# Performance work log

Hardware: AMD Instinct MI355X
Metric: run time of the kernel (lower is better)

The kernel has to match this reference:

```python
import math
import jax, jax.numpy as jnp
from jax import lax
import numpy as np


D_MODEL = 1024
BATCH = 2
SEQ = 8192
DEPTH = 2

N_META = 16
CHUNK = 128
PAD = CHUNK
ROPE_THETA = 10000.0
EPS = 1e-6
LB_FLOOR = 1e-30
RET_HEADS = 4
RET_DK = 128
RET_DV = 256
HG_HEADS = 8
HG_DK = 128
HG_DV = 128
DA_HEADS = 8
DA_DH = 64
DA_DV = 2 * DA_DH
N_BRANCH = 3
BRANCH_WIDTH = 1024
D_FF = 2816
CONV_W = 3
Q_BLOCK = 128
MASK_VALUE = -1e30
RET_QK_W = RET_HEADS * RET_DK
RET_V_W = RET_HEADS * RET_DV
HG_K_W = HG_HEADS * HG_DK
HG_V_W = HG_HEADS * HG_DV
DA_QK_W = DA_HEADS * 2 * DA_DH
DA_V_W = DA_HEADS * DA_DV
IN_SPLITS = (RET_QK_W, RET_QK_W, RET_V_W, RET_V_W, HG_K_W, HG_K_W, HG_V_W, HG_V_W, DA_QK_W, DA_QK_W, DA_V_W, N_BRANCH * D_MODEL)
IN_WIDTH = sum(IN_SPLITS)
F32 = jnp.float32


def _rms(x):
    xf = x.astype(F32)
    return xf * lax.rsqrt(jnp.mean(xf * xf, axis=-1, keepdims=True) + EPS)


def rms_norm(x, g):
    return (_rms(x) * g.astype(F32)).astype(x.dtype)


def rope(x, pos):
    d = x.shape[-1]
    inv = ROPE_THETA ** (-jnp.arange(0, d, 2, dtype=F32) / d)
    ang = pos.astype(F32)[:, None] * inv[None, :]
    cos = jnp.cos(ang)[None, :, None, :]
    sin = jnp.sin(ang)[None, :, None, :]
    x1, x2 = jnp.split(x, 2, axis=-1)
    return jnp.concatenate([x1 * cos - x2 * sin, x2 * cos + x1 * sin], axis=-1)


def to_chunks(x):
    b, l = x.shape[:2]
    return jnp.swapaxes(x.reshape((b, l // CHUNK, CHUNK) + x.shape[2:]), 0, 1)


def from_chunks(x):
    n, b = x.shape[:2]
    return jnp.swapaxes(x, 0, 1).reshape((b, n * CHUNK) + x.shape[3:])


def retention(q, k, v, gate, valid, pos):
    b = q.shape[0]
    q = rope(q, pos)
    k = jnp.where(valid[None, :, None, None], rope(k, pos) * RET_DK ** -0.5, 0.0)
    log_g = jnp.log1p(-jnp.exp2(-5.0 - jnp.arange(RET_HEADS, dtype=F32)))
    idx = jnp.arange(CHUNK, dtype=F32)
    gap = idx[:, None] - idx[None, :]
    intra = jnp.where(gap >= 0, jnp.exp(log_g[:, None, None] * jnp.maximum(gap, 0.0)), 0.0)
    q_dec = jnp.exp(log_g[:, None] * (idx[None, :] + 1.0))
    k_dec = jnp.exp(log_g[:, None] * (CHUNK - 1.0 - idx[None, :]))
    c_dec = jnp.exp(log_g * CHUNK)[None, :, None, None]

    def step(state, xs):
        qc, kc, vc = xs
        s = jnp.einsum('bqhd,bkhd->bhqk', qc, kc) * intra[None]
        o = jnp.einsum('bhqk,bkhe->bqhe', s, vc) + jnp.einsum('bqhd,hq,bhde->bqhe', qc, q_dec, state)
        state = c_dec * state + jnp.einsum('bkhd,hk,bkhe->bhde', kc, k_dec, vc)
        return state, o

    s0 = jnp.zeros((b, RET_HEADS, RET_DK, RET_DV), F32)
    _, o = lax.scan(step, s0, (to_chunks(q), to_chunks(k), to_chunks(v)))
    o = _rms(from_chunks(o)) * jax.nn.silu(gate)
    return o.reshape(b, -1, RET_V_W)


def hgrn2(q, f_logit, inp, gate, lb, valid):
    b = q.shape[0]
    lbh = lb.reshape(HG_HEADS, HG_DK)
    log_f = jnp.logaddexp(jnp.log(jnp.maximum(lbh, LB_FLOOR)), jnp.log1p(-lbh) + jax.nn.log_sigmoid(f_logit))
    k = (1.0 - lbh) * jax.nn.sigmoid(-f_logit)
    v = jnp.where(valid[None, :, None, None], inp, 0.0)
    causal = jnp.tril(jnp.ones((CHUNK, CHUNK), bool))[None, :, :, None, None]

    def step(state, xs):
        qc, kc, vc, lfc = xs
        cb = jnp.cumsum(lfc, axis=1)
        rel = cb[:, :, None] - cb[:, None, :]
        dec = jnp.where(causal, jnp.exp(jnp.where(causal, rel, 0.0)), 0.0)
        a = jnp.einsum('bqhd,bkhd,bqkhd->bhqk', qc, kc, dec)
        o = jnp.einsum('bhqk,bkhe->bqhe', a, vc) + jnp.einsum('bqhd,bhde->bqhe', qc * jnp.exp(cb), state)
        c_end = cb[:, -1]
        state = jnp.exp(c_end)[..., None] * state + jnp.einsum('bkhd,bkhe->bhde', kc * jnp.exp(c_end[:, None] - cb), vc)
        return state, o

    s0 = jnp.zeros((b, HG_HEADS, HG_DK, HG_DV), F32)
    _, o = lax.scan(step, s0, (to_chunks(q), to_chunks(k), to_chunks(v), to_chunks(log_f)))
    o = _rms(from_chunks(o)) * jax.nn.silu(gate)
    return o.reshape(b, -1, HG_V_W)


def diff_attention(q, k, v, lam_p, subln_g, lambda_init, valid, pos):
    b, l = q.shape[:2]
    lp = lam_p.astype(F32)
    lam = jnp.exp(jnp.sum(lp[0] * lp[1])) - jnp.exp(jnp.sum(lp[2] * lp[3])) + lambda_init
    q = rope(q.reshape(b, l, 2 * DA_HEADS, DA_DH), pos).reshape(b, l, DA_HEADS, 2, DA_DH) * DA_DH ** -0.5
    k = rope(k.reshape(b, l, 2 * DA_HEADS, DA_DH), pos).reshape(b, l, DA_HEADS, 2, DA_DH)
    n_blk = l // Q_BLOCK
    q_blocks = jnp.swapaxes(q.reshape(b, n_blk, Q_BLOCK, DA_HEADS, 2, DA_DH), 0, 1)
    key_pos = jnp.arange(l)

    def block(args):
        qb, bi = args
        s = jnp.einsum('bqhmd,bkhmd->bhmqk', qb, k)
        q_pos = bi * Q_BLOCK + jnp.arange(Q_BLOCK)
        allowed = (key_pos[None, :] <= q_pos[:, None]) & valid[None, :]
        p = jax.nn.softmax(jnp.where(allowed, s, MASK_VALUE), axis=-1)
        w = p[:, :, 0] - lam * p[:, :, 1]
        return jnp.einsum('bhqk,bkhe->bqhe', w, v)

    o = lax.map(block, (q_blocks, jnp.arange(n_blk)))
    o = jnp.swapaxes(o, 0, 1).reshape(b, l, DA_HEADS, DA_DV)
    o = _rms(o) * subln_g.astype(F32) * (1.0 - lambda_init)
    return o.reshape(b, l, DA_V_W)


def mixer(hn, w_in, w_branch, w_out, lb, lam_p, subln_g, lambda_init, valid, pos):
    b, l, _ = hn.shape
    proj = (hn @ w_in).astype(F32)
    offs = [int(o) for o in np.cumsum(IN_SPLITS)[:-1]]
    rq, rk, rv, rg, hq, hf, hi, hg, dq, dk, dv, mg = jnp.split(proj, offs, axis=-1)
    o_ret = retention(rq.reshape(b, l, RET_HEADS, RET_DK), rk.reshape(b, l, RET_HEADS, RET_DK),
                      rv.reshape(b, l, RET_HEADS, RET_DV), rg.reshape(b, l, RET_HEADS, RET_DV), valid, pos)
    o_hg = hgrn2(hq.reshape(b, l, HG_HEADS, HG_DK), hf.reshape(b, l, HG_HEADS, HG_DK),
                 hi.reshape(b, l, HG_HEADS, HG_DV), hg.reshape(b, l, HG_HEADS, HG_DV), lb, valid)
    o_da = diff_attention(dq.reshape(b, l, DA_HEADS, 2, DA_DH), dk.reshape(b, l, DA_HEADS, 2, DA_DH),
                          dv.reshape(b, l, DA_HEADS, DA_DV), lam_p, subln_g, lambda_init, valid, pos)
    branches = jnp.stack([o_ret, o_hg, o_da], axis=2)
    y_b = jnp.einsum('blnc,ncd->blnd', branches, w_branch.astype(F32))
    gates = jax.nn.sigmoid(mg.reshape(b, l, N_BRANCH, D_MODEL))
    y = jnp.sum(gates * y_b, axis=2)
    return y.astype(hn.dtype) @ w_out


def conv_ffn(hn, w_ffn_in, conv_w, conv_b, w_ffn_out, valid):
    l = hn.shape[1]
    u = jnp.where(valid[None, :, None], hn @ w_ffn_in, 0.0)
    up = jnp.pad(u, ((0, 0), (CONV_W - 1, 0), (0, 0)))
    c = conv_b + sum(conv_w[j] * up[:, j:j + l] for j in range(CONV_W))
    gate, val = jnp.split(c, 2, axis=-1)
    return (jax.nn.silu(gate) * val) @ w_ffn_out


def setup_inputs(seed: int = 0) -> dict:
    key = jax.random.key(seed)
    ks = jax.random.split(key, 16)

    def nrm(k, shape, scale):
        return jax.random.normal(k, shape, F32) * scale

    return {
        'x': nrm(ks[0], (BATCH, SEQ, D_MODEL), 1.0),
        'meta': nrm(ks[1], (N_META, D_MODEL), 1.0),
        'norm_mix_g': 1.0 + nrm(ks[2], (DEPTH, D_MODEL), 0.02),
        'w_in': nrm(ks[3], (DEPTH, D_MODEL, IN_WIDTH), D_MODEL ** -0.5),
        'w_branch': nrm(ks[4], (DEPTH, N_BRANCH, BRANCH_WIDTH, D_MODEL), BRANCH_WIDTH ** -0.5),
        'w_out': nrm(ks[5], (DEPTH, D_MODEL, D_MODEL), D_MODEL ** -0.5),
        'hg_lb': nrm(ks[6], (DEPTH, HG_K_W), 0.1),
        'da_lambda': nrm(ks[7], (DEPTH, 4, DA_DH), 0.1),
        'da_subln_g': 1.0 + nrm(ks[8], (DEPTH, DA_DV), 0.02),
        'norm_ffn_g': 1.0 + nrm(ks[9], (DEPTH, D_MODEL), 0.02),
        'w_ffn_in': nrm(ks[10], (DEPTH, D_MODEL, 2 * D_FF), D_MODEL ** -0.5),
        'ffn_conv_w': nrm(ks[11], (DEPTH, CONV_W, 2 * D_FF), CONV_W ** -0.5),
        'ffn_conv_b': nrm(ks[12], (DEPTH, 2 * D_FF), 0.01),
        'w_ffn_out': nrm(ks[13], (DEPTH, D_FF, D_MODEL), D_FF ** -0.5),
        'norm_final_g': 1.0 + nrm(ks[14], (D_MODEL,), 0.02),
    }


def reference(x, meta, norm_mix_g, w_in, w_branch, w_out, hg_lb, da_lambda, da_subln_g,
              norm_ffn_g, w_ffn_in, ffn_conv_w, ffn_conv_b, w_ffn_out, norm_final_g):
    b, s, d = x.shape
    l = PAD + s
    h = jnp.concatenate([jnp.zeros((b, PAD - N_META, d), x.dtype),
                         jnp.broadcast_to(meta[None].astype(x.dtype), (b, N_META, d)), x], axis=1)
    t = jnp.arange(l)
    valid = t >= PAD - N_META
    pos = t - (PAD - N_META)
    lb_soft = jax.nn.softmax(hg_lb.astype(F32), axis=0)
    lbs = jnp.cumsum(lb_soft, axis=0) - lb_soft[0]
    for li in range(DEPTH):
        lambda_init = 0.8 - 0.6 * math.exp(-0.3 * li)
        h = h + mixer(rms_norm(h, norm_mix_g[li]), w_in[li], w_branch[li], w_out[li], lbs[li],
                      da_lambda[li], da_subln_g[li], lambda_init, valid, pos)
        h = h + conv_ffn(rms_norm(h, norm_ffn_g[li]), w_ffn_in[li], ffn_conv_w[li], ffn_conv_b[li],
                         w_ffn_out[li], valid)
    h = rms_norm(h, norm_final_g)
    return h[:, PAD:]
```

## Files before the change

### kernel.hip

```cpp
#include <hip/hip_runtime.h>
#include <hip/hip_cooperative_groups.h>
#include <cstdio>
#include <cstdint>
namespace cg = cooperative_groups;

typedef unsigned short bf16_t;
typedef __attribute__((ext_vector_type(8))) short bf16x8;
typedef __attribute__((ext_vector_type(4))) short bf16x4;
typedef __attribute__((ext_vector_type(4))) float f32x4;
typedef __attribute__((ext_vector_type(4))) unsigned u32x4;

#define DEV __device__ __forceinline__
#define MFMA(a, b, c) __builtin_amdgcn_mfma_f32_16x16x32_bf16(a, b, c, 0, 0, 0)

constexpr int LT = 8320;
constexpr int NCH = 65;
constexpr int NTHR = 512;
constexpr int LDS_BYTES = 144 * 1024;
constexpr int INW = 13312;
constexpr int DFF = 2816;

constexpr size_t SZ_ACT = (size_t)LT * 1024 * 2;
constexpr size_t OFF_WIN = 0;
constexpr size_t OFF_WB = OFF_WIN + (size_t)INW * 1024 * 2;
// ... 89 lines not shown
                  const bf16_t* __restrict__ Bt, int ldb, int K, bf16_t* lds) {
  constexpr int LS = 64, A_SZ = 128 * LS, B_SZ = BN * LS, NB = BN / 64;
  const int tid = get_tid(), lane = tid & 63, wave = tid >> 6, wm = wave >> 1, wn = wave & 1;
  const int lr = lane & 15, lg = lane >> 4;
  bf16_t* As = lds;
  bf16_t* Bs = lds + 2 * A_SZ;
  const int crow = tid >> 3, ckc = (tid & 7) * 8;
  const int cks = ((tid & 7) ^ ((crow >> 1) & 7)) * 8;
  const int sw0 = (lg ^ ((lr >> 1) & 7)) * 8, sw1 = sw0 ^ 32;
  const bf16_t* ga = A + (size_t)crow * lda + ckc;
  const bf16_t* gb = Bt + (size_t)crow * ldb + ckc;
  u32x4 ra0, ra1, rb0, rb1, rb2, rb3;
#define GLOAD(k0)                                                        \
  ra0 = *(const u32x4*)(ga + (k0));                                      \
  ra1 = *(const u32x4*)(ga + (size_t)64 * lda + (k0));                   \
  rb0 = *(const u32x4*)(gb + (k0));                                      \
  rb1 = *(const u32x4*)(gb + (size_t)64 * ldb + (k0));                   \
  if (NB == 4) {                                                         \
    rb2 = *(const u32x4*)(gb + (size_t)128 * ldb + (k0));                \
    rb3 = *(const u32x4*)(gb + (size_t)192 * ldb + (k0));                \
  }
#define LSTORE(buf)                                                      \
  *(u32x4*)(As + (buf) * A_SZ + crow * LS + cks) = ra0;                  \
  *(u32x4*)(As + (buf) * A_SZ + (crow + 64) * LS + cks) = ra1;           \
  *(u32x4*)(Bs + (buf) * B_SZ + crow * LS + cks) = rb0;                  \
  *(u32x4*)(Bs + (buf) * B_SZ + (crow + 64) * LS + cks) = rb1;           \
  if (NB == 4) {                                                         \
    *(u32x4*)(Bs + (buf) * B_SZ + (crow + 128) * LS + cks) = rb2;        \
    *(u32x4*)(Bs + (buf) * B_SZ + (crow + 192) * LS + cks) = rb3;        \
  }
  const int nk = K / 64;
  const int aoff = (wm * 32 + lr) * LS;
  const int boff = (wn * (BN / 2) + lr) * LS;
  GLOAD(0)
  __syncthreads();
  LSTORE(0)
  GLOAD(64)
  __syncthreads();
  for (int kt = 0; kt < nk; kt++) {
    const int cur = kt & 1;
    LSTORE(cur ^ 1)
    {
      const int kn = (kt + 2 < nk) ? kt + 2 : nk - 1;
      GLOAD(kn * 64)
    }
    __builtin_amdgcn_sched_barrier(0);
    gemm_compute<BN, TRANS>(acc, As + cur * A_SZ + aoff, Bs + cur * B_SZ + boff, sw0, sw1);
    __syncthreads();
  }
#undef GLOAD
#undef LSTORE
}

template <int BN>
DEV void gemm256_compute(f32x4 (&acc)[4][BN / 32], const bf16_t* as, const bf16_t* bs, int sw0, int sw1) {
  constexpr int LS = 64, NJ = BN / 32;
#pragma unroll
  for (int ks = 0; ks < 2; ks++) {
    const int sw = ks == 0 ? sw0 : sw1;
    bf16x8 a[4];
#pragma unroll
    for (int i = 0; i < 4; i++) a[i] = *(const bf16x8*)(as + i * 16 * LS + sw);
#pragma unroll
    for (int j = 0; j < NJ; j++) {
      bf16x8 bb = *(const bf16x8*)(bs + j * 16 * LS + sw);
#pragma unroll
      for (int i = 0; i < 4; i++) acc[i][j] = MFMA(bb, a[i], acc[i][j]);
    }
  }
}

template <int BN>
DEV void gemm256_acc(f32x4 (&acc)[4][BN / 32], const bf16_t* __restrict__ A, int lda, int m_valid,
                     const bf16_t* __restrict__ Bt, int ldb, int K, bf16_t* lds) {
  constexpr int LS = 64, A_SZ = 256 * LS, B_SZ = BN * LS, NB = BN / 64;
  const int tid = get_tid(), lane = tid & 63, wave = tid >> 6, wm = wave >> 1, wn = wave & 1;
  const int lr = lane & 15, lg = lane >> 4;
  bf16_t* As = lds;
  bf16_t* Bs = lds + 2 * A_SZ;
  const int crow = tid >> 3, ckc = (tid & 7) * 8;
  const int cks = ((tid & 7) ^ ((crow >> 1) & 7)) * 8;
  const int sw0 = (lg ^ ((lr >> 1) & 7)) * 8, sw1 = sw0 ^ 32;
  const bf16_t* ga0 = A + (size_t)min(crow, m_valid - 1) * lda + ckc;
  const bf16_t* ga1 = A + (size_t)min(crow + 64, m_valid - 1) * lda + ckc;
  const bf16_t* ga2 = A + (size_t)min(crow + 128, m_valid - 1) * lda + ckc;
  const bf16_t* ga3 = A + (size_t)min(crow + 192, m_valid - 1) * lda + ckc;
  const bf16_t* gb = Bt + (size_t)crow * ldb + ckc;
  u32x4 ra0, ra1, ra2, ra3, rb0, rb1, rb2, rb3;
#define GLOAD(k0)                                                        \
  ra0 = *(const u32x4*)(ga0 + (k0));                                     \
  ra1 = *(const u32x4*)(ga1 + (k0));                                     \
  ra2 = *(const u32x4*)(ga2 + (k0));                                     \
  ra3 = *(const u32x4*)(ga3 + (k0));                                     \
  rb0 = *(const u32x4*)(gb + (k0));                                      \
  rb1 = *(const u32x4*)(gb + (size_t)64 * ldb + (k0));                   \
  if (NB == 4) {                                                         \
    rb2 = *(const u32x4*)(gb + (size_t)128 * ldb + (k0));                \
    rb3 = *(const u32x4*)(gb + (size_t)192 * ldb + (k0));                \
  }
#define LSTORE(buf)                                                      \
  *(u32x4*)(As + (buf) * A_SZ + crow * LS + cks) = ra0;                  \
  *(u32x4*)(As + (buf) * A_SZ + (crow + 64) * LS + cks) = ra1;           \
  *(u32x4*)(As + (buf) * A_SZ + (crow + 128) * LS + cks) = ra2;          \
  *(u32x4*)(As + (buf) * A_SZ + (crow + 192) * LS + cks) = ra3;          \
  *(u32x4*)(Bs + (buf) * B_SZ + crow * LS + cks) = rb0;                  \
  *(u32x4*)(Bs + (buf) * B_SZ + (crow + 64) * LS + cks) = rb1;           \
  if (NB == 4) {                                                         \
    *(u32x4*)(Bs + (buf) * B_SZ + (crow + 128) * LS + cks) = rb2;        \
    *(u32x4*)(Bs + (buf) * B_SZ + (crow + 192) * LS + cks) = rb3;        \
  }
  const int nk = K / 64;
  const int aoff = (wm * 64 + lr) * LS;
  const int boff = (wn * (BN / 2) + lr) * LS;
  GLOAD(0)
  __syncthreads();
  LSTORE(0)
  GLOAD(64)
  __syncthreads();
  for (int kt = 0; kt < nk; kt++) {
    const int cur = kt & 1;
    LSTORE(cur ^ 1)
    {
      const int kn = (kt + 2 < nk) ? kt + 2 : nk - 1;
      GLOAD(kn * 64)
    }
    __builtin_amdgcn_sched_barrier(0);
    gemm256_compute<BN>(acc, As + cur * A_SZ + aoff, Bs + cur * B_SZ + boff, sw0, sw1);
    __syncthreads();
  }
#undef GLOAD
#undef LSTORE
}

DEV void tconv_tiles4(const float* __restrict__ src, int K, int N, bf16_t* __restrict__ dst, int idx0, int ntn, float* tile) {
  const int tid = get_tid();
  const int r = tid >> 4, c4 = (tid & 15) * 4;
  float4 v[4][2];
#pragma unroll
  for (int u = 0; u < 4; u++) {
    const int idx = idx0 + u, tk = idx / ntn, tn = idx - tk * ntn;
#pragma unroll
    for (int i = 0; i < 2; i++) v[u][i] = *(const float4*)(src + (size_t)(tk * 64 + r + i * 32) * N + tn * 64 + c4);
  }
  __syncthreads();
#pragma unroll
  for (int u = 0; u < 4; u++)
#pragma unroll
    for (int i = 0; i < 2; i++) {
      float* t = tile + u * (64 * 65) + (r + i * 32) * 65 + c4;
      t[0] = v[u][i].x; t[1] = v[u][i].y; t[2] = v[u][i].z; t[3] = v[u][i].w;
    }
  __syncthreads();
  const int n = tid >> 3, k8 = (tid & 7) * 8;
#pragma unroll
  for (int u = 0; u < 4; u++) {
    const int idx = idx0 + u, tk = idx / ntn, tn = idx - tk * ntn;
    const float* t = tile + u * (64 * 65);
    u32x4 o;
    o[0] = pack2(t[(k8 + 0) * 65 + n], t[(k8 + 1) * 65 + n]);
    o[1] = pack2(t[(k8 + 2) * 65 + n], t[(k8 + 3) * 65 + n]);
    o[2] = pack2(t[(k8 + 4) * 65 + n], t[(k8 + 5) * 65 + n]);
    o[3] = pack2(t[(k8 + 6) * 65 + n], t[(k8 + 7) * 65 + n]);
    *(u32x4*)(dst + (size_t)(tn * 64 + n) * K + tk * 64 + k8) = o;
  }
}

DEV void phase_convert(const Params& p, int layer, unsigned char* lds) {
  unsigned char* ws = p.ws;
  float* tile = (float*)lds;
  for (int g = get_bid(); g < 1616; g += gridDim.x) {
    const float* src; bf16_t* dst; int K, N, gi;
    if (g < 832) { gi = g; src = p.in[3] + (size_t)layer * 1024 * INW; K = 1024; N = INW; dst = (bf16_t*)(ws + OFF_WIN); }
    else if (g < 832 + 192) { gi = g - 832; const int br = gi >> 6; gi &= 63; src = p.in[4] + ((size_t)layer * 3 + br) * 1024 * 1024; K = 1024; N = 1024; dst = (bf16_t*)(ws + OFF_WB) + (size_t)br * 1024 * 1024; }
    else if (g < 1088) { gi = g - 1024; src = p.in[5] + (size_t)layer * 1024 * 1024; K = 1024; N = 1024; dst = (bf16_t*)(ws + OFF_WO); }
    else if (g < 1440) { gi = g - 1088; src = p.in[10] + (size_t)layer * 1024 * 5632; K = 1024; N = 5632; dst = (bf16_t*)(ws + OFF_WFI); }
    else { gi = g - 1440; src = p.in[13] + (size_t)layer * 2816 * 1024; K = 2816; N = 1024; dst = (bf16_t*)(ws + OFF_WFO); }
    tconv_tiles4(src, K, N, dst, gi * 4, N / 64, (float*)tile);
  }
}

// ... 38 lines not shown
    const double ad = (double)ang;
    const double n = rint(ad * 0.15915494309189535);
    const float rr = (float)(ad - n * 6.283185307179586);
    float2 cs; cs.x = __cosf(rr); cs.y = __sinf(rr);
    if (f < 64) R128[(size_t)t * 64 + f] = cs; else R64[(size_t)t * 32 + (f - 64)] = cs;
  }
}

DEV void phase_norm(const Params& p, int b, const float* __restrict__ g, bf16_t* __restrict__ dst) {
  const int lane = get_tid() & 63, wave = get_tid() >> 6;
  for (int row = get_bid() * 8 + wave; row < LT; row += gridDim.x * 8) {
    const float* src = hrow(p, b, row);
    float4 v[4]; float ss = 0.f;
#pragma unroll
    for (int k = 0; k < 4; k++) { v[k] = *(const float4*)(src + k * 256 + lane * 4); ss += v[k].x * v[k].x + v[k].y * v[k].y + v[k].z * v[k].z + v[k].w * v[k].w; }
#pragma unroll
    for (int o = 1; o < 64; o <<= 1) ss += shfl_xor_l(ss, o, lane);
    const float rs = rsqrtf(ss * (1.f / 1024.f) + 1e-6f);
#pragma unroll
    for (int k = 0; k < 4; k++) {
      float4 gg = *(const float4*)(g + k * 256 + lane * 4);
      uint2 o; o.x = pack2(v[k].x * rs * gg.x, v[k].y * rs * gg.y); o.y = pack2(v[k].z * rs * gg.z, v[k].w * rs * gg.w);
      *(uint2*)(dst + (size_t)row * 1024 + k * 256 + lane * 4) = o;
    }
  }
}

DEV void phase_final(const Params& p) {
  const float* g = p.in[14];
  const int lane = get_tid() & 63, wave = get_tid() >> 6;
  for (int row = get_bid() * 8 + wave; row < 2 * 8192; row += gridDim.x * 8) {
    const float* src = p.out + (size_t)row * 1024;
    float4 v[4]; float ss = 0.f;
#pragma unroll
    for (int k = 0; k < 4; k++) { v[k] = *(const float4*)(src + k * 256 + lane * 4); ss += v[k].x * v[k].x + v[k].y * v[k].y + v[k].z * v[k].z + v[k].w * v[k].w; }
#pragma unroll
    for (int o = 1; o < 64; o <<= 1) ss += shfl_xor_l(ss, o, lane);
    const float rs = rsqrtf(ss * (1.f / 1024.f) + 1e-6f);
#pragma unroll
    for (int k = 0; k < 4; k++) {
      float4 gg = *(const float4*)(g + k * 256 + lane * 4);
      float4 o = make_float4(v[k].x * rs * gg.x, v[k].y * rs * gg.y, v[k].z * rs * gg.z, v[k].w * rs * gg.w);
      *(float4*)(p.out + (size_t)row * 1024 + k * 256 + lane * 4) = o;
    }
  }
}

DEV void tile_map(int it, int MT, int NG, int& mt, int& nt) {
  const int ng = it / (MT * NG), rem = it - ng * (MT * NG);
  mt = rem / NG; nt = ng * NG + (rem - mt * NG);
}
DEV int vblock() { const int b = get_bid(), G = (int)gridDim.x; return ((G & 7) == 0) ? (b & 7) * (G >> 3) + (b >> 3) : b; }

DEV void phase_projA(const Params& p, int layer, int b, unsigned char* ldsraw) {
  unsigned char* ws = p.ws;
  bf16_t* lds = (bf16_t*)ldsraw;
  const bf16_t* HN = (const bf16_t*)(ws + OFF_HN) + (size_t)b * LT * 1024;
  const bf16_t* WIN = (const bf16_t*)(ws + OFF_WIN);
  const float2* R128 = (const float2*)(ws + OFF_R128);
  const float2* R64 = (const float2*)(ws + OFF_R64);
  for (int item = vblock(); item < 65 * 32; item += gridDim.x) {
    int nt, mt; tile_map(item, 65, 4, mt, nt);
    int n0, seg, segstart;
    if (nt < 8) { n0 = nt * 256; seg = nt < 2 ? 0 : (nt < 4 ? 1 : 2); segstart = seg == 0 ? 0 : (seg == 1 ? 512 : 1024); }
    else if (nt < 20) { n0 = 3072 + (nt - 8) * 256; seg = 3 + (nt - 8) / 4; segstart = 3072 + (seg - 3) * 1024; }
    else { n0 = 7168 + (nt - 20) * 256; seg = 6 + (nt - 20) / 4; segstart = 7168 + (seg - 6) * 1024; }
    const bf16_t* A = HN + (size_t)mt * 128 * 1024;
    const bf16_t* Bt = WIN + (size_t)n0 * 1024;
    f32x4 acc[2][8];
#pragma unroll
    for (int i = 0; i < 2; i++)
#pragma unroll
      for (int j = 0; j < 8; j++) acc[i][j] = (f32x4){0.f, 0.f, 0.f, 0.f};
    if (seg == 0 || seg == 3 || seg == 6 || seg == 7) {
      gemm_acc<256, false>(acc, A, 1024, Bt, 1024, 1024, lds);
      const int tid = get_tid(), lane = tid & 63, wave = tid >> 6, wm = wave >> 1, wn = wave & 1; const int lr = lane & 15, lg = lane >> 4; (void)tid; (void)lane; (void)wm; (void)wn; (void)lr; (void)lg;
      const int cw = (n0 - segstart) + wn * 128;
      bf16_t* dstb; int ld;
      if (seg == 0) { dstb = (bf16_t*)(ws + OFF_RQ); ld = 512; }
      else if (seg == 3) { dstb = (bf16_t*)(ws + OFF_HQ); ld = 1024; }
      else if (seg == 6) { dstb = (bf16_t*)(ws + OFF_DQ); ld = 1024; }
      else { dstb = (bf16_t*)(ws + OFF_DK); ld = 1024; }
#pragma unroll
      for (int i = 0; i < 2; i++) {
        const int t = mt * 128 + wm * 32 + i * 16 + lr;
        if (seg == 0) {
          const float2* tab = R128 + (size_t)t * 64;
#pragma unroll
          for (int j = 0; j < 4; j++)
#pragma unroll
            for (int r = 0; r < 4; r++) {
              float2 cs = tab[j * 16 + lg * 4 + r];
              float x1 = acc[i][j][r], x2 = acc[i][j + 4][r];
              acc[i][j][r] = x1 * cs.x - x2 * cs.y;
              acc[i][j + 4][r] = x2 * cs.x + x1 * cs.y;
            }
        } else if (seg == 6 || seg == 7) {
          const float2* tab = R64 + (size_t)t * 32;
          const float sc = (seg == 6) ? (0.125f * 1.4426950408889634f) : 1.f;
#pragma unroll
          for (int jq = 0; jq < 4; jq++) {
            const int j = (jq & 1) + (jq >> 1) * 4;
#pragma unroll
            for (int r = 0; r < 4; r++) {
              float2 cs = tab[(jq & 1) * 16 + lg * 4 + r];
              float x1 = acc[i][j][r], x2 = acc[i][j + 2][r];
              acc[i][j][r] = (x1 * cs.x - x2 * cs.y) * sc;
              acc[i][j + 2][r] = (x2 * cs.x + x1 * cs.y) * sc;
            }
          }
        }
        bf16_t* dst = dstb + (size_t)t * ld + cw;
#pragma unroll
        for (int j = 0; j < 8; j++) *(uint2*)(dst + j * 16 + lg * 4) = pack4(acc[i][j]);
      }
    } else {
      gemm_acc<256, true>(acc, A, 1024, Bt, 1024, 1024, lds);
      const int tid = get_tid(), lane = tid & 63, wave = tid >> 6, wm = wave >> 1, wn = wave & 1; const int lr = lane & 15, lg = lane >> 4; (void)tid; (void)lane; (void)wm; (void)wn; (void)lr; (void)lg;
      const int cw = (n0 - segstart) + wn * 128;
      if (seg == 1) {
        bf16_t* RK = (bf16_t*)(ws + OFF_RK);
        bf16_t* RKT = (bf16_t*)(ws + OFF_RKT);
        const int h = cw >> 7;
        const float l2g = log2f(1.f - ex2(-5.f - (float)h));
#pragma unroll
        for (int i = 0; i < 2; i++) {
          const int mb = wm * 32 + i * 16 + lg * 4;
#pragma unroll
          for (int j = 0; j < 4; j++)
#pragma unroll
            for (int r = 0; r < 4; r++) {
              const int t = mt * 128 + mb + r;
              float2 cs = R128[(size_t)t * 64 + j * 16 + lr];
              const float sc = (t >= 112) ? 0.08838834764831845f : 0.f;
              float x1 = acc[i][j][r], x2 = acc[i][j + 4][r];
              acc[i][j][r] = (x1 * cs.x - x2 * cs.y) * sc;
              acc[i][j + 4][r] = (x2 * cs.x + x1 * cs.y) * sc;
            }
#pragma unroll
          for (int j = 0; j < 8; j++) {
            const int col = cw + j * 16 + lr;
            f32x4 kd;
#pragma unroll
            for (int r = 0; r < 4; r++) {
              const int t = mt * 128 + mb + r;
              RK[(size_t)t * 512 + col] = f2bf(acc[i][j][r]);
              kd[r] = acc[i][j][r] * ex2(l2g * (float)(127 - (mb + r)));
            }
            *(uint2*)(RKT + (size_t)col * LT + mt * 128 + mb) = pack4(kd);
          }
        }
      } else if (seg == 2 || seg == 5 || seg == 8) {
        bf16_t* dT = (bf16_t*)(ws + (seg == 2 ? OFF_RVT : (seg == 5 ? OFF_HVT : OFF_DVT)));
#pragma unroll
        for (int i = 0; i < 2; i++) {
          const int mb = wm * 32 + i * 16 + lg * 4;
#pragma unroll
          for (int j = 0; j < 8; j++) {
            const int col = cw + j * 16 + lr;
            f32x4 v = acc[i][j];
            if (seg == 5) {
#pragma unroll
              for (int r = 0; r < 4; r++) if (mt * 128 + mb + r < 112) v[r] = 0.f;
            }
            *(uint2*)(dT + (size_t)col * LT + mt * 128 + mb) = pack4(v);
          }
        }
      } else {
        float* Lf = (float*)ldsraw;
        float* HCB = (float*)(ws + OFF_HCB);
        bf16_t* HK = (bf16_t*)(ws + OFF_HK);
        bf16_t* HKET = (bf16_t*)(ws + OFF_HKET);
        float* HDEC = (float*)(ws + OFF_HDEC);
        const float* lbp = p.in[6];
#pragma unroll
        for (int j = 0; j < 8; j++) {
          const int col = cw + j * 16 + lr;
          float lb = 0.f;
          if (layer == 1) lb = 1.f / (1.f + __expf(lbp[col] - lbp[1024 + col]));
#pragma unroll
          for (int i = 0; i < 2; i++)
#pragma unroll
            for (int r = 0; r < 4; r++) {
              const int m = wm * 32 + i * 16 + lg * 4 + r;
              const float z = acc[i][j][r];
              const float kk = (1.f - lb) / (1.f + __expf(z));
              const float lf = fmaxf(log1pf(-kk), -69.0776f);
              acc[i][j][r] = kk;
              Lf[m * 260 + wn * 128 + j * 16 + lr] = lf;
            }
        }
        __syncthreads();
        {
          const int colL = tid & 255, half = tid >> 8;
          float run = 0.f;
          for (int rr = 0; rr < 64; rr++) {
            float* q = &Lf[(half * 64 + rr) * 260 + colL];
            run += *q; *q = run;
          }
        }
        __syncthreads();
#pragma unroll
        for (int j = 0; j < 8; j++) {
          const int colL = wn * 128 + j * 16 + lr;
          const int col = cw + j * 16 + lr;
          const float ft = Lf[63 * 260 + colL];
          const float cend = Lf[127 * 260 + colL] + ft;
#pragma unroll
          for (int i = 0; i < 2; i++) {
            const int mb = wm * 32 + i * 16 + lg * 4;
            f32x4 ke;
#pragma unroll
            for (int r = 0; r < 4; r++) {
              const int m = mb + r;
              const int t = mt * 128 + m;
              const float cb = Lf[m * 260 + colL] + (m >= 64 ? ft : 0.f);
              HCB[(size_t)t * 1024 + col] = cb;
              HK[(size_t)t * 1024 + col] = f2bf(acc[i][j][r]);
              ke[r] = acc[i][j][r] * __expf(cend - cb);
              if (m == 127) HDEC[mt * 1024 + col] = __expf(cend);
            }
            *(uint2*)(HKET + (size_t)col * LT + mt * 128 + mb) = pack4(ke);
          }
        }
        __syncthreads();
      }
    }
  }
}

DEV void phase_U(const Params& p, unsigned char* ldsraw) {
  unsigned char* ws = p.ws;
  bf16_t* lds = (bf16_t*)ldsraw;
  for (int item = get_bid(); item < 1040; item += gridDim.x) {
    const bf16_t *A, *Bt; bf16_t* dst;
    if (item < 520) {
      const int h = item & 3, rest = item >> 2, mh = rest & 1, c = rest >> 1;
      A = (const bf16_t*)(ws + OFF_RVT) + (size_t)(h * 256 + mh * 128) * LT + c * 128;
      Bt = (const bf16_t*)(ws + OFF_RKT) + (size_t)(h * 128) * LT + c * 128;
      dst = (bf16_t*)(ws + OFF_STR) + ((size_t)(h * 65 + c) * 256 + mh * 128) * 128;
    } else {
      const int it = item - 520, h = it & 7, c = it >> 3;
      A = (const bf16_t*)(ws + OFF_HVT) + (size_t)(h * 128) * LT + c * 128;
      Bt = (const bf16_t*)(ws + OFF_HKET) + (size_t)(h * 128) * LT + c * 128;
      dst = (bf16_t*)(ws + OFF_STH) + ((size_t)(h * 65 + c) * 128) * 128;
    }
    f32x4 acc[2][4];
#pragma unroll
    for (int i = 0; i < 2; i++)
#pragma unroll
      for (int j = 0; j < 4; j++) acc[i][j] = (f32x4){0.f, 0.f, 0.f, 0.f};
    gemm_acc<128, false>(acc, A, LT, Bt, LT, 128, lds);
      const int tid = get_tid(), lane = tid & 63, wave = tid >> 6, wm = wave >> 1, wn = wave & 1; const int lr = lane & 15, lg = lane >> 4; (void)tid; (void)lane; (void)wm; (void)wn; (void)lr; (void)lg;
#pragma unroll
    for (int i = 0; i < 2; i++)
#pragma unroll
      for (int j = 0; j < 4; j++)
        *(uint2*)(dst + (size_t)(wm * 32 + i * 16 + lr) * 128 + wn * 64 + j * 16 + lg * 4) = pack4(acc[i][j]);
  }
}

DEV void phase_scan(const Params& p) {
  unsigned char* ws = p.ws;
  const float* HDEC = (const float*)(ws + OFF_HDEC);
  for (int task = get_bid() * NTHR + get_tid(); task < 65536; task += gridDim.x * NTHR) {
    bf16_t* base; size_t stride; int h, d4; bool hg;
    float dec0 = 0.f;
    if (task < 32768) {
      const int v = task; d4 = (v & 31) * 4; const int e = (v >> 5) & 255; h = v >> 13; hg = false;
      base = (bf16_t*)(ws + OFF_STR) + ((size_t)(h * 65) * 256 + e) * 128 + d4; stride = 256 * 128;
      dec0 = ex2(128.f * log2f(1.f - ex2(-5.f - (float)h)));
    } else {
      const int v = task - 32768; d4 = (v & 31) * 4; const int e = (v >> 5) & 127; h = v >> 12; hg = true;
      base = (bf16_t*)(ws + OFF_STH) + ((size_t)(h * 65) * 128 + e) * 128 + d4; stride = 128 * 128;
    }
    float c0 = 0.f, c1 = 0.f, c2 = 0.f, c3 = 0.f;
    for (int cg0 = 0; cg0 < 65; cg0 += 13) {
      uint2 u[13]; float4 dc[13];
#pragma unroll
// ... 70 lines not shown
    const int kb1 = qb > 0 ? 1 : 0;
    ALOAD(kb1)
  }
  __syncthreads();
  for (int kb = 0; kb <= qb; kb++) {
    const int cur = kb & 1;
    const bf16_t* kp = KV + cur * TS + lr * PS + grp * 64 + lg * 8;
    const bf16_t* vq = KV + 2 * TS + cur * TS + lr * PS + lg * 4;
    {
      bf16_t* sp = KV + (cur ^ 1) * TS + lrow * PS + lc8;
      ASTORE(sp)
    }
    __builtin_amdgcn_sched_barrier(0);
    f32x4 s[2][8];
    {
#pragma unroll
      for (int j = 0; j < 8; j++) {
        const bf16x8 kf0 = *(const bf16x8*)(kp + j * 16 * PS);
        const bf16x8 kf1 = *(const bf16x8*)(kp + j * 16 * PS + 32);
        s[0][j] = MFMA(kf0, a00, ((f32x4){0.f, 0.f, 0.f, 0.f}));
        s[1][j] = MFMA(kf0, a10, ((f32x4){0.f, 0.f, 0.f, 0.f}));
        s[0][j] = MFMA(kf1, a01, s[0][j]);
        s[1][j] = MFMA(kf1, a11, s[1][j]);
      }
    }
    __builtin_amdgcn_sched_barrier(0);
    {
      const int kbn = (kb + 2 <= qb) ? kb + 2 : qb;
      ALOAD(kbn)
    }
    __builtin_amdgcn_sched_barrier(0);
    if (kb == qb || kb == 0) {
#pragma unroll
      for (int i = 0; i < 2; i++)
#pragma unroll
        for (int j = 0; j < 8; j++)
#pragma unroll
          for (int r = 0; r < 4; r++) {
            const int key = kb * 128 + j * 16 + lg * 4 + r;
            if (key > qrow0 + 16 * i || key < 112) s[i][j][r] = -1e30f;
          }
    }
    float al[2];
#pragma unroll
    for (int i = 0; i < 2; i++) {
      float mx = -1e30f;
#pragma unroll
      for (int j = 0; j < 8; j++)
#pragma unroll
        for (int r = 0; r < 4; r++) mx = fmaxf(mx, s[i][j][r]);
      mx = fmaxf(mx, shfl_xor_l(mx, 16, lane));
      mx = fmaxf(mx, shfl_xor_l(mx, 32, lane));
      const float mold = i == 0 ? mrun0 : mrun1;
      const float mnew = fmaxf(mold, mx);
      al[i] = ex2(mold - mnew);
      float ps = 0.f;
#pragma unroll
      for (int j = 0; j < 8; j++)
#pragma unroll
        for (int r = 0; r < 4; r++) { const float pv = ex2(s[i][j][r] - mnew); s[i][j][r] = pv; ps += pv; }
      if (i == 0) { mrun0 = mnew; lrun0 = lrun0 * al[0] + ps; } else { mrun1 = mnew; lrun1 = lrun1 * al[1] + ps; }
    }
    if (__builtin_amdgcn_ballot_w64(al[0] != 1.f || al[1] != 1.f) != 0ull) {
#pragma unroll
      for (int i = 0; i < 2; i++) {
        float ao[4];
#pragma unroll
        for (int r = 0; r < 4; r++) ao[r] = shfl_l(al[i], lg * 4 + r);
#pragma unroll
        for (int je = 0; je < 8; je++)
#pragma unroll
          for (int r = 0; r < 4; r++) o[i][je][r] *= ao[r];
      }
    }
#pragma unroll
    for (int ks = 0; ks < 4; ks++) {
      union { u32x4 u; bf16x8 v; } pf0, pf1;
      pf0.u[0] = pack2(s[0][2 * ks][0], s[0][2 * ks][1]);
      pf0.u[1] = pack2(s[0][2 * ks][2], s[0][2 * ks][3]);
      pf0.u[2] = pack2(s[0][2 * ks + 1][0], s[0][2 * ks + 1][1]);
      pf0.u[3] = pack2(s[0][2 * ks + 1][2], s[0][2 * ks + 1][3]);
      pf1.u[0] = pack2(s[1][2 * ks][0], s[1][2 * ks][1]);
      pf1.u[1] = pack2(s[1][2 * ks][2], s[1][2 * ks][3]);
      pf1.u[2] = pack2(s[1][2 * ks + 1][0], s[1][2 * ks + 1][1]);
      pf1.u[3] = pack2(s[1][2 * ks + 1][2], s[1][2 * ks + 1][3]);
#pragma unroll
      for (int je = 0; je < 8; je++) {
        const bf16_t* vp = vq + je * 16 * PS + ks * 32;
        union { uint2 u[2]; bf16x8 v; } vf;
        vf.u[0] = *(const uint2*)vp;
        vf.u[1] = *(const uint2*)(vp + 16);
        o[0][je] = MFMA(pf0.v, vf.v, o[0][je]);
        o[1][je] = MFMA(pf1.v, vf.v, o[1][je]);
      }
    }
    __builtin_amdgcn_sched_barrier(0);
    __syncthreads();
  }
#undef ASTORE
#undef ALOAD
#pragma unroll
  for (int i = 0; i < 2; i++) {
    float l = i == 0 ? lrun0 : lrun1;
    l += shfl_xor_l(l, 16, lane);
    l += shfl_xor_l(l, 32, lane);
    const float inv = l > 0.f ? 1.f / l : 0.f;
#pragma unroll
// ... 759 lines not shown
```

Before: 5.249 ms.

## Use 256-row GEMM tiles for projection A and add lazy softmax rescaling

Projection A now handles most row blocks with 256x256 tiles (gemm256 gains a transposed variant) and falls back to 128-row tiles for the first block and the HGRN segment, whose cumulative-sum epilogue needs 128-row chunks. The epilogues move into templated helpers. This doubles reuse of each weight tile and cuts tile count, at the cost of more accumulator registers and a more complex schedule with two loops. The attention softmax also updates the running max only when it grows by more than 8, so the output rescale runs less often. This relies on the bounded growth of the exponentials staying within float range.

```diff
diff --git a/kernel.hip b/kernel.hip
--- a/kernel.hip
+++ b/kernel.hip
@@ -165,7 +165,7 @@
 #undef LSTORE
 }
 
-template <int BN>
+template <int BN, bool TRANS>
 DEV void gemm256_compute(f32x4 (&acc)[4][BN / 32], const bf16_t* as, const bf16_t* bs, int sw0, int sw1) {
   constexpr int LS = 64, NJ = BN / 32;
 #pragma unroll
@@ -178,12 +178,12 @@
     for (int j = 0; j < NJ; j++) {
       bf16x8 bb = *(const bf16x8*)(bs + j * 16 * LS + sw);
 #pragma unroll
-      for (int i = 0; i < 4; i++) acc[i][j] = MFMA(bb, a[i], acc[i][j]);
-    }
-  }
-}
-
-template <int BN>
+      for (int i = 0; i < 4; i++) acc[i][j] = TRANS ? MFMA(a[i], bb, acc[i][j]) : MFMA(bb, a[i], acc[i][j]);
+    }
+  }
+}
+
+template <int BN, bool TRANS = false>
 DEV void gemm256_acc(f32x4 (&acc)[4][BN / 32], const bf16_t* __restrict__ A, int lda, int m_valid,
                      const bf16_t* __restrict__ Bt, int ldb, int K, bf16_t* lds) {
   constexpr int LS = 64, A_SZ = 256 * LS, B_SZ = BN * LS, NB = BN / 64;
@@ -238,7 +238,7 @@
       GLOAD(kn * 64)
     }
     __builtin_amdgcn_sched_barrier(0);
-    gemm256_compute<BN>(acc, As + cur * A_SZ + aoff, Bs + cur * B_SZ + boff, sw0, sw1);
+    gemm256_compute<BN, TRANS>(acc, As + cur * A_SZ + aoff, Bs + cur * B_SZ + boff, sw0, sw1);
     __syncthreads();
   }
 #undef GLOAD
@@ -383,19 +383,208 @@
 }
 DEV int vblock() { const int b = get_bid(), G = (int)gridDim.x; return ((G & 7) == 0) ? (b & 7) * (G >> 3) + (b >> 3) : b; }
 
+template <int NI>
+DEV void projA_epiN(const Params& p, f32x4 (&acc)[NI][8], int seg, int cw, int trow0, int lr, int lg) {
+  unsigned char* ws = p.ws;
+  const float2* R128 = (const float2*)(ws + OFF_R128);
+  const float2* R64 = (const float2*)(ws + OFF_R64);
+  bf16_t* dstb; int ld;
+  if (seg == 0) { dstb = (bf16_t*)(ws + OFF_RQ); ld = 512; }
+  else if (seg == 3) { dstb = (bf16_t*)(ws + OFF_HQ); ld = 1024; }
+  else if (seg == 6) { dstb = (bf16_t*)(ws + OFF_DQ); ld = 1024; }
+  else { dstb = (bf16_t*)(ws + OFF_DK); ld = 1024; }
+#pragma unroll
+  for (int i = 0; i < NI; i++) {
+    const int t = trow0 + i * 16 + lr;
+    if (seg == 0) {
+      const float2* tab = R128 + (size_t)t * 64;
+#pragma unroll
+      for (int j = 0; j < 4; j++)
+#pragma unroll
+        for (int r = 0; r < 4; r++) {
+          float2 cs = tab[j * 16 + lg * 4 + r];
+          float x1 = acc[i][j][r], x2 = acc[i][j + 4][r];
+          acc[i][j][r] = x1 * cs.x - x2 * cs.y;
+          acc[i][j + 4][r] = x2 * cs.x + x1 * cs.y;
+        }
+    } else if (seg == 6 || seg == 7) {
+      const float2* tab = R64 + (size_t)t * 32;
+      const float sc = (seg == 6) ? (0.125f * 1.4426950408889634f) : 1.f;
+#pragma unroll
+      for (int jq = 0; jq < 4; jq++) {
+        const int j = (jq & 1) + (jq >> 1) * 4;
+#pragma unroll
+        for (int r = 0; r < 4; r++) {
+          float2 cs = tab[(jq & 1) * 16 + lg * 4 + r];
+          float x1 = acc[i][j][r], x2 = acc[i][j + 2][r];
+          acc[i][j][r] = (x1 * cs.x - x2 * cs.y) * sc;
+          acc[i][j + 2][r] = (x2 * cs.x + x1 * cs.y) * sc;
+        }
+      }
+    }
+    bf16_t* dst = dstb + (size_t)t * ld + cw;
+#pragma unroll
+    for (int j = 0; j < 8; j++) *(uint2*)(dst + j * 16 + lg * 4) = pack4(acc[i][j]);
+    __builtin_amdgcn_sched_barrier(0);
+  }
+}
+
+template <int NI>
+DEV void projA_epiT(const Params& p, int layer, f32x4 (&acc)[NI][8], int seg, int cw, int trow0, int wn,
+                    int mloc0, int lr, int lg, int tid, unsigned char* ldsraw) {
+  unsigned char* ws = p.ws;
+  const float2* R128 = (const float2*)(ws + OFF_R128);
+  if (seg == 1) {
+    bf16_t* RK = (bf16_t*)(ws + OFF_RK);
+    bf16_t* RKT = (bf16_t*)(ws + OFF_RKT);
+    const int h = cw >> 7;
+    const float l2g = log2f(1.f - ex2(-5.f - (float)h));
+#pragma unroll
+    for (int i = 0; i < NI; i++) {
+      const int tb = trow0 + i * 16 + lg * 4;
+#pragma unroll
+      for (int j = 0; j < 4; j++)
+#pragma unroll
+        for (int r = 0; r < 4; r++) {
+          const int t = tb + r;
+          float2 cs = R128[(size_t)t * 64 + j * 16 + lr];
+          const float sc = (t >= 112) ? 0.08838834764831845f : 0.f;
+          float x1 = acc[i][j][r], x2 = acc[i][j + 4][r];
+          acc[i][j][r] = (x1 * cs.x - x2 * cs.y) * sc;
+          acc[i][j + 4][r] = (x2 * cs.x + x1 * cs.y) * sc;
+        }
+#pragma unroll
+      for (int j = 0; j < 8; j++) {
+        const int col = cw + j * 16 + lr;
+        f32x4 kd;
+#pragma unroll
+        for (int r = 0; r < 4; r++) {
+          const int t = tb + r;
+          RK[(size_t)t * 512 + col] = f2bf(acc[i][j][r]);
+          kd[r] = acc[i][j][r] * ex2(l2g * (float)(127 - (t & 127)));
+        }
+        *(uint2*)(RKT + (size_t)col * LT + tb) = pack4(kd);
+      }
+      __builtin_amdgcn_sched_barrier(0);
+    }
+  } else if (seg == 2 || seg == 5 || seg == 8) {
+    bf16_t* dT = (bf16_t*)(ws + (seg == 2 ? OFF_RVT : (seg == 5 ? OFF_HVT : OFF_DVT)));
+#pragma unroll
+    for (int i = 0; i < NI; i++) {
+      const int tb = trow0 + i * 16 + lg * 4;
+#pragma unroll
+      for (int j = 0; j < 8; j++) {
+        const int col = cw + j * 16 + lr;
+        f32x4 v = acc[i][j];
+        if (seg == 5) {
+#pragma unroll
+          for (int r = 0; r < 4; r++) if (tb + r < 112) v[r] = 0.f;
+        }
+        *(uint2*)(dT + (size_t)col * LT + tb) = pack4(v);
+      }
+      __builtin_amdgcn_sched_barrier(0);
+    }
+  } else if constexpr (NI == 2) {
+    float* Lf = (float*)ldsraw;
+    float* HCB = (float*)(ws + OFF_HCB);
+    bf16_t* HK = (bf16_t*)(ws + OFF_HK);
+    bf16_t* HKET = (bf16_t*)(ws + OFF_HKET);
+    float* HDEC = (float*)(ws + OFF_HDEC);
+    const float* lbp = p.in[6];
+#pragma unroll
+    for (int j = 0; j < 8; j++) {
+      const int col = cw + j * 16 + lr;
+      float lb = 0.f;
+      if (layer == 1) lb = 1.f / (1.f + __expf(lbp[col] - lbp[1024 + col]));
+#pragma unroll
+      for (int i = 0; i < 2; i++)
+#pragma unroll
+        for (int r = 0; r < 4; r++) {
+          const int m = mloc0 + i * 16 + lg * 4 + r;
+          const float z = acc[i][j][r];
+          const float kk = (1.f - lb) / (1.f + __expf(z));
+          const float lf = fmaxf(log1pf(-kk), -69.0776f);
+          acc[i][j][r] = kk;
+          Lf[m * 260 + wn * 128 + j * 16 + lr] = lf;
+        }
+    }
+    __syncthreads();
+    {
+      const int colL = tid & 255, half = tid >> 8;
+      float run = 0.f;
+      for (int rr = 0; rr < 64; rr++) {
+        float* q = &Lf[(half * 64 + rr) * 260 + colL];
+        run += *q; *q = run;
+      }
+    }
+    __syncthreads();
+#pragma unroll
+    for (int j = 0; j < 8; j++) {
+      const int colL = wn * 128 + j * 16 + lr;
+      const int col = cw + j * 16 + lr;
+      const float ft = Lf[63 * 260 + colL];
+      const float cend = Lf[127 * 260 + colL] + ft;
+#pragma unroll
+      for (int i = 0; i < 2; i++) {
+        const int mb = mloc0 + i * 16 + lg * 4;
+        const int tb = trow0 + i * 16 + lg * 4;
+        f32x4 ke;
+#pragma unroll
+        for (int r = 0; r < 4; r++) {
+          const int m = mb + r;
+          const int t = tb + r;
+          const float cb = Lf[m * 260 + colL] + (m >= 64 ? ft : 0.f);
+          HCB[(size_t)t * 1024 + col] = cb;
+          HK[(size_t)t * 1024 + col] = f2bf(acc[i][j][r]);
+          ke[r] = acc[i][j][r] * __expf(cend - cb);
+          if (m == 127) HDEC[(t >> 7) * 1024 + col] = __expf(cend);
+        }
+        *(uint2*)(HKET + (size_t)col * LT + tb) = pack4(ke);
+      }
+    }
+    __syncthreads();
+  }
+}
+
+DEV void projA_seg(int nt, int& n0, int& seg, int& segstart) {
+  if (nt < 8) { n0 = nt * 256; seg = nt < 2 ? 0 : (nt < 4 ? 1 : 2); segstart = seg == 0 ? 0 : (seg == 1 ? 512 : 1024); }
+  else if (nt < 20) { n0 = 3072 + (nt - 8) * 256; seg = 3 + (nt - 8) / 4; segstart = 3072 + (seg - 3) * 1024; }
+  else { n0 = 7168 + (nt - 20) * 256; seg = 6 + (nt - 20) / 4; segstart = 7168 + (seg - 6) * 1024; }
+}
+
 DEV void phase_projA(const Params& p, int layer, int b, unsigned char* ldsraw) {
   unsigned char* ws = p.ws;
   bf16_t* lds = (bf16_t*)ldsraw;
   const bf16_t* HN = (const bf16_t*)(ws + OFF_HN) + (size_t)b * LT * 1024;
   const bf16_t* WIN = (const bf16_t*)(ws + OFF_WIN);
-  const float2* R128 = (const float2*)(ws + OFF_R128);
-  const float2* R64 = (const float2*)(ws + OFF_R64);
-  for (int item = vblock(); item < 65 * 32; item += gridDim.x) {
-    int nt, mt; tile_map(item, 65, 4, mt, nt);
-    int n0, seg, segstart;
-    if (nt < 8) { n0 = nt * 256; seg = nt < 2 ? 0 : (nt < 4 ? 1 : 2); segstart = seg == 0 ? 0 : (seg == 1 ? 512 : 1024); }
-    else if (nt < 20) { n0 = 3072 + (nt - 8) * 256; seg = 3 + (nt - 8) / 4; segstart = 3072 + (seg - 3) * 1024; }
-    else { n0 = 7168 + (nt - 20) * 256; seg = 6 + (nt - 20) / 4; segstart = 7168 + (seg - 6) * 1024; }
+  const int G = (int)gridDim.x, vb = vblock();
+  for (int item = vb; item < 32 * 28; item += G) {
+    int ntb, mt; tile_map(item, 32, 4, mt, ntb);
+    const int nt = ntb < 12 ? ntb : ntb + 4;
+    int n0, seg, segstart; projA_seg(nt, n0, seg, segstart);
+    const int row0 = 128 + mt * 256;
+    const bf16_t* A = HN + (size_t)row0 * 1024;
+    const bf16_t* Bt = WIN + (size_t)n0 * 1024;
+    f32x4 acc[4][8];
+#pragma unroll
+    for (int i = 0; i < 4; i++)
+#pragma unroll
+      for (int j = 0; j < 8; j++) acc[i][j] = (f32x4){0.f, 0.f, 0.f, 0.f};
+    if (seg == 0 || seg == 3 || seg == 6 || seg == 7) {
+      gemm256_acc<256, false>(acc, A, 1024, 256, Bt, 1024, 1024, lds);
+      const int tid = get_tid(), lane = tid & 63, wave = tid >> 6, wm = wave >> 1, wn = wave & 1; const int lr = lane & 15, lg = lane >> 4;
+      projA_epiN<4>(p, acc, seg, (n0 - segstart) + wn * 128, row0 + wm * 64, lr, lg);
+    } else {
+      gemm256_acc<256, true>(acc, A, 1024, 256, Bt, 1024, 1024, lds);
+      const int tid = get_tid(), lane = tid & 63, wave = tid >> 6, wm = wave >> 1, wn = wave & 1; const int lr = lane & 15, lg = lane >> 4;
+      projA_epiT<4>(p, layer, acc, seg, (n0 - segstart) + wn * 128, row0 + wm * 64, wn, (wm & 1) * 64, lr, lg, tid, ldsraw);
+    }
+  }
+  for (int s = (vb + G / 2) % G; s < 288; s += G) {
+    int nt, mt;
+    if (s < 28) { mt = 0; nt = s < 12 ? s : s + 4; }
+    else { const int q = s - 28; mt = q >> 2; nt = 12 + (q & 3); }
+    int n0, seg, segstart; projA_seg(nt, n0, seg, segstart);
     const bf16_t* A = HN + (size_t)mt * 128 * 1024;
     const bf16_t* Bt = WIN + (size_t)n0 * 1024;
     f32x4 acc[2][8];
@@ -405,157 +594,12 @@
       for (int j = 0; j < 8; j++) acc[i][j] = (f32x4){0.f, 0.f, 0.f, 0.f};
     if (seg == 0 || seg == 3 || seg == 6 || seg == 7) {
       gemm_acc<256, false>(acc, A, 1024, Bt, 1024, 1024, lds);
-      const int tid = get_tid(), lane = tid & 63, wave = tid >> 6, wm = wave >> 1, wn = wave & 1; const int lr = lane & 15, lg = lane >> 4; (void)tid; (void)lane; (void)wm; (void)wn; (void)lr; (void)lg;
-      const int cw = (n0 - segstart) + wn * 128;
-      bf16_t* dstb; int ld;
-      if (seg == 0) { dstb = (bf16_t*)(ws + OFF_RQ); ld = 512; }
-      else if (seg == 3) { dstb = (bf16_t*)(ws + OFF_HQ); ld = 1024; }
-      else if (seg == 6) { dstb = (bf16_t*)(ws + OFF_DQ); ld = 1024; }
-      else { dstb = (bf16_t*)(ws + OFF_DK); ld = 1024; }
-#pragma unroll
-      for (int i = 0; i < 2; i++) {
-        const int t = mt * 128 + wm * 32 + i * 16 + lr;
-        if (seg == 0) {
-          const float2* tab = R128 + (size_t)t * 64;
-#pragma unroll
-          for (int j = 0; j < 4; j++)
-#pragma unroll
-            for (int r = 0; r < 4; r++) {
-              float2 cs = tab[j * 16 + lg * 4 + r];
-              float x1 = acc[i][j][r], x2 = acc[i][j + 4][r];
-              acc[i][j][r] = x1 * cs.x - x2 * cs.y;
-              acc[i][j + 4][r] = x2 * cs.x + x1 * cs.y;
-            }
-        } else if (seg == 6 || seg == 7) {
-          const float2* tab = R64 + (size_t)t * 32;
-          const float sc = (seg == 6) ? (0.125f * 1.4426950408889634f) : 1.f;
-#pragma unroll
-          for (int jq = 0; jq < 4; jq++) {
-            const int j = (jq & 1) + (jq >> 1) * 4;
-#pragma unroll
-            for (int r = 0; r < 4; r++) {
-              float2 cs = tab[(jq & 1) * 16 + lg * 4 + r];
-              float x1 = acc[i][j][r], x2 = acc[i][j + 2][r];
-              acc[i][j][r] = (x1 * cs.x - x2 * cs.y) * sc;
-              acc[i][j + 2][r] = (x2 * cs.x + x1 * cs.y) * sc;
-            }
-          }
-        }
-        bf16_t* dst = dstb + (size_t)t * ld + cw;
-#pragma unroll
-        for (int j = 0; j < 8; j++) *(uint2*)(dst + j * 16 + lg * 4) = pack4(acc[i][j]);
-      }
+      const int tid = get_tid(), lane = tid & 63, wave = tid >> 6, wm = wave >> 1, wn = wave & 1; const int lr = lane & 15, lg = lane >> 4;
+      projA_epiN<2>(p, acc, seg, (n0 - segstart) + wn * 128, mt * 128 + wm * 32, lr, lg);
     } else {
       gemm_acc<256, true>(acc, A, 1024, Bt, 1024, 1024, lds);
-      const int tid = get_tid(), lane = tid & 63, wave = tid >> 6, wm = wave >> 1, wn = wave & 1; const int lr = lane & 15, lg = lane >> 4; (void)tid; (void)lane; (void)wm; (void)wn; (void)lr; (void)lg;
-      const int cw = (n0 - segstart) + wn * 128;
-      if (seg == 1) {
-        bf16_t* RK = (bf16_t*)(ws + OFF_RK);
-        bf16_t* RKT = (bf16_t*)(ws + OFF_RKT);
-        const int h = cw >> 7;
-        const float l2g = log2f(1.f - ex2(-5.f - (float)h));
-#pragma unroll
-        for (int i = 0; i < 2; i++) {
-          const int mb = wm * 32 + i * 16 + lg * 4;
-#pragma unroll
-          for (int j = 0; j < 4; j++)
-#pragma unroll
-            for (int r = 0; r < 4; r++) {
-              const int t = mt * 128 + mb + r;
-              float2 cs = R128[(size_t)t * 64 + j * 16 + lr];
-              const float sc = (t >= 112) ? 0.08838834764831845f : 0.f;
-              float x1 = acc[i][j][r], x2 = acc[i][j + 4][r];
-              acc[i][j][r] = (x1 * cs.x - x2 * cs.y) * sc;
-              acc[i][j + 4][r] = (x2 * cs.x + x1 * cs.y) * sc;
-            }
-#pragma unroll
-          for (int j = 0; j < 8; j++) {
-            const int col = cw + j * 16 + lr;
-            f32x4 kd;
-#pragma unroll
-            for (int r = 0; r < 4; r++) {
-              const int t = mt * 128 + mb + r;
-              RK[(size_t)t * 512 + col] = f2bf(acc[i][j][r]);
-              kd[r] = acc[i][j][r] * ex2(l2g * (float)(127 - (mb + r)));
-            }
-            *(uint2*)(RKT + (size_t)col * LT + mt * 128 + mb) = pack4(kd);
-          }
-        }
-      } else if (seg == 2 || seg == 5 || seg == 8) {
-        bf16_t* dT = (bf16_t*)(ws + (seg == 2 ? OFF_RVT : (seg == 5 ? OFF_HVT : OFF_DVT)));
-#pragma unroll
-        for (int i = 0; i < 2; i++) {
-          const int mb = wm * 32 + i * 16 + lg * 4;
-#pragma unroll
-          for (int j = 0; j < 8; j++) {
-            const int col = cw + j * 16 + lr;
-            f32x4 v = acc[i][j];
-            if (seg == 5) {
-#pragma unroll
-              for (int r = 0; r < 4; r++) if (mt * 128 + mb + r < 112) v[r] = 0.f;
-            }
-            *(uint2*)(dT + (size_t)col * LT + mt * 128 + mb) = pack4(v);
-          }
-        }
-      } else {
-        float* Lf = (float*)ldsraw;
-        float* HCB = (float*)(ws + OFF_HCB);
-        bf16_t* HK = (bf16_t*)(ws + OFF_HK);
-        bf16_t* HKET = (bf16_t*)(ws + OFF_HKET);
-        float* HDEC = (float*)(ws + OFF_HDEC);
-        const float* lbp = p.in[6];
-#pragma unroll
-        for (int j = 0; j < 8; j++) {
-          const int col = cw + j * 16 + lr;
-          float lb = 0.f;
-          if (layer == 1) lb = 1.f / (1.f + __expf(lbp[col] - lbp[1024 + col]));
-#pragma unroll
-          for (int i = 0; i < 2; i++)
-#pragma unroll
-            for (int r = 0; r < 4; r++) {
-              const int m = wm * 32 + i * 16 + lg * 4 + r;
-              const float z = acc[i][j][r];
-              const float kk = (1.f - lb) / (1.f + __expf(z));
-              const float lf = fmaxf(log1pf(-kk), -69.0776f);
-              acc[i][j][r] = kk;
-              Lf[m * 260 + wn * 128 + j * 16 + lr] = lf;
-            }
-        }
-        __syncthreads();
-        {
-          const int colL = tid & 255, half = tid >> 8;
-          float run = 0.f;
-          for (int rr = 0; rr < 64; rr++) {
-            float* q = &Lf[(half * 64 + rr) * 260 + colL];
-            run += *q; *q = run;
-          }
-        }
-        __syncthreads();
-#pragma unroll
-        for (int j = 0; j < 8; j++) {
-          const int colL = wn * 128 + j * 16 + lr;
-          const int col = cw + j * 16 + lr;
-          const float ft = Lf[63 * 260 + colL];
-          const float cend = Lf[127 * 260 + colL] + ft;
-#pragma unroll
-          for (int i = 0; i < 2; i++) {
-            const int mb = wm * 32 + i * 16 + lg * 4;
-            f32x4 ke;
-#pragma unroll
-            for (int r = 0; r < 4; r++) {
-              const int m = mb + r;
-              const int t = mt * 128 + m;
-              const float cb = Lf[m * 260 + colL] + (m >= 64 ? ft : 0.f);
-              HCB[(size_t)t * 1024 + col] = cb;
-              HK[(size_t)t * 1024 + col] = f2bf(acc[i][j][r]);
-              ke[r] = acc[i][j][r] * __expf(cend - cb);
-              if (m == 127) HDEC[mt * 1024 + col] = __expf(cend);
-            }
-            *(uint2*)(HKET + (size_t)col * LT + mt * 128 + mb) = pack4(ke);
-          }
-        }
-        __syncthreads();
-      }
+      const int tid = get_tid(), lane = tid & 63, wave = tid >> 6, wm = wave >> 1, wn = wave & 1; const int lr = lane & 15, lg = lane >> 4;
+      projA_epiT<2>(p, layer, acc, seg, (n0 - segstart) + wn * 128, mt * 128 + wm * 32, wn, wm * 32, lr, lg, tid, ldsraw);
     }
   }
 }
@@ -732,7 +776,7 @@
       mx = fmaxf(mx, shfl_xor_l(mx, 16, lane));
       mx = fmaxf(mx, shfl_xor_l(mx, 32, lane));
       const float mold = i == 0 ? mrun0 : mrun1;
-      const float mnew = fmaxf(mold, mx);
+      const float mnew = (mx > mold + 8.f) ? mx : mold;
       al[i] = ex2(mold - mnew);
       float ps = 0.f;
 #pragma unroll
```

New measurement: 5.061 ms. -3.6%, faster.
